# Kernel optimization log

Measured on AMD Instinct MI355X. Metric: run time of the kernel, lower is better.

The kernel has to match this reference:

```python
import jax, jax.numpy as jnp
from jax import lax
import numpy as np

D_MODEL = 1024
BATCH = 1
SEQ = 16384
DEPTH = 2
DEC_BATCH = 128
DEC_SEQ = 4
PAST_LEN = 16384

A_DK = 64
A_DV = 64
A_WIDTH = D_MODEL // 4
A_HEADS = A_WIDTH // A_DK
HGRN_CHUNK = 64
B_WIDTH = D_MODEL // 4
B_GROUPS = 4
CONV_WIDTH = 31
C_HEAD_DIM = 64
C_WIDTH = D_MODEL // 2
C_HEADS = C_WIDTH // C_HEAD_DIM
C_KV_HEADS = C_HEADS // 4
C_GROUP = C_HEADS // C_KV_HEADS
WINDOW = 128
ROPE_THETA = 10000.0
MIX_WIDTH = A_WIDTH + B_WIDTH + C_WIDTH
IN_COLS = 4 * A_WIDTH + 2 * B_WIDTH + C_WIDTH + 2 * C_KV_HEADS * C_HEAD_DIM
D_FF = -(-(8 * D_MODEL) // (3 * 256)) * 256
PLE_DIM = 256
EPS = 1e-6


def _rmsnorm(x, g):
    xf = x.astype(jnp.float32)
    y = xf * lax.rsqrt(jnp.mean(xf * xf, axis=-1, keepdims=True) + EPS)
    return (y * g.astype(jnp.float32)).astype(x.dtype)


def _rope(x, pos):
    half = x.shape[-1] // 2
    inv = ROPE_THETA ** (-jnp.arange(half, dtype=jnp.float32) / half)
    ang = pos[:, None] * inv[None, :]
    cos = jnp.cos(ang)[:, None, :]
    sin = jnp.sin(ang)[:, None, :]
    xf = x.astype(jnp.float32)
    x1, x2 = xf[..., :half], xf[..., half:]
    return jnp.concatenate([x1 * cos - x2 * sin, x2 * cos + x1 * sin], axis=-1).astype(x.dtype)


def _hgrn_chunk(S, xs):
    q, k, v, g = xs
    C = q.shape[1]
    G = jnp.cumsum(g, axis=1)
    causal = jnp.tril(jnp.ones((C, C), dtype=bool))[None, :, :, None, None]
    decay = jnp.exp(jnp.where(causal, G[:, :, None] - G[:, None, :], -jnp.inf))
    att = jnp.einsum('bthk,btshk,bshk->bhts', q, decay, k)
    o = jnp.einsum('bhts,bshv->bthv', att, v) + jnp.einsum('bthk,bhkv->bthv', q * jnp.exp(G), S)
    G_end = G[:, -1]
    S = jnp.exp(G_end)[..., None] * S + jnp.einsum('bshk,bshv->bhkv', k * jnp.exp(G_end[:, None] - G), v)
    return S, o


def _hgrn(S0, q, k, v, g):
    B, T, H, _ = q.shape
    C = min(HGRN_CHUNK, T)
    n = T // C

    def chunks(a):
        return a.reshape(B, n, C, H, a.shape[-1]).swapaxes(0, 1)

    S, o = lax.scan(_hgrn_chunk, S0, (chunks(q), chunks(k), chunks(v), chunks(g)))
    return S, o.swapaxes(0, 1).reshape(B, T, H, -1)


def _conv_module(u, buf, w, b, ln_g, ln_b):
    B, T, Cw = u.shape
    xpad = jnp.concatenate([buf.astype(u.dtype), u], axis=1)
    y = lax.conv_general_dilated(xpad, w[:, None, :].astype(u.dtype), (1,), 'VALID',
                                 dimension_numbers=('NWC', 'WIO', 'NWC'), feature_group_count=Cw)
    y = y.astype(jnp.float32) + b.astype(jnp.float32)
    yg = y.reshape(B, T, B_GROUPS, Cw // B_GROUPS)
    mu = jnp.mean(yg, axis=-1, keepdims=True)
    var = jnp.mean(jnp.square(yg - mu), axis=-1, keepdims=True)
    y = ((yg - mu) * lax.rsqrt(var + EPS)).reshape(B, T, Cw) * ln_g.astype(jnp.float32) + ln_b.astype(jnp.float32)
    return jax.nn.silu(y).astype(u.dtype), xpad[:, -(CONV_WIDTH - 1):]


def _sink_attention(q, k, v, mask, sinks):
    s = jnp.einsum('...qhgd,...khd->...hgqk', q, k).astype(jnp.float32) * (C_HEAD_DIM ** -0.5)
    s = jnp.where(mask[..., None, None, :, :], s, -jnp.inf)
    sink = sinks.astype(jnp.float32).reshape(C_KV_HEADS, C_GROUP)[:, :, None, None]
    m = jnp.maximum(jnp.max(s, axis=-1, keepdims=True), sink)
    p = jnp.exp(s - m)
    p = p / (jnp.sum(p, axis=-1, keepdims=True) + jnp.exp(sink - m))
    return jnp.einsum('...hgqk,...khd->...qhgd', p.astype(v.dtype), v)


def _swa_prompt(q, k, v, sinks):
    B, T = q.shape[:2]
    nb = T // WINDOW
    qb = q.reshape(B, nb, WINDOW, C_KV_HEADS, C_GROUP, C_HEAD_DIM)

    def band(a):
        ab = a.reshape(B, nb, WINDOW, C_KV_HEADS, C_HEAD_DIM)
        prev = jnp.pad(ab[:, :-1], ((0, 0), (1, 0), (0, 0), (0, 0), (0, 0)))
        return jnp.concatenate([prev, ab], axis=2)

    i = jnp.arange(WINDOW)[:, None]
    j = jnp.arange(2 * WINDOW)[None, :]
    rel = WINDOW + i - j
    key_pos = jnp.arange(nb)[:, None, None] * WINDOW - WINDOW + j[None]
    mask = (rel >= 0) & (rel <= WINDOW) & (key_pos >= 0)
    o = _sink_attention(qb, band(k), band(v), mask, sinks)
    return o.reshape(B, T, C_WIDTH)


def _swa_sample(q, k, v, kbuf, vbuf, start, sinks):
    B, T = q.shape[:2]
    w_buf = kbuf.shape[1]
    k_all = jnp.concatenate([kbuf.astype(k.dtype), k], axis=1)
    v_all = jnp.concatenate([vbuf.astype(v.dtype), v], axis=1)
    q_pos = start + jnp.arange(T)
    k_pos = start - w_buf + jnp.arange(w_buf + T)
    rel = q_pos[:, None] - k_pos[None, :]
    mask = (rel >= 0) & (rel <= WINDOW)
    o = _sink_attention(q.reshape(B, T, C_KV_HEADS, C_GROUP, C_HEAD_DIM), k_all, v_all, mask, sinks)
    return o.reshape(B, T, C_WIDTH), k_all[:, -w_buf:], v_all[:, -w_buf:]


def _layer(x, p, start, s_hgrn, conv_buf, kbuf, vbuf, lb, wl):
    (w_in, a_onorm, conv_w, conv_b, conv_ln_g, conv_ln_b, q_norm, k_norm, sinks, w_out,
     norm_mix, norm_ffn, w_gate, w_up, w_down, ple_norm, w_ple_gate, w_ple_proj) = wl
    B, T, _ = x.shape
    f32 = jnp.float32
    z = _rmsnorm(x, norm_mix) @ w_in
    kv_w = C_KV_HEADS * C_HEAD_DIM
    sizes = [A_WIDTH] * 4 + [B_WIDTH] * 2 + [C_WIDTH, kv_w, kv_w]
    aq, af, ai, ag, bu, bg, cq, ck, cv = jnp.split(z, np.cumsum(sizes)[:-1].tolist(), axis=-1)

    def heads(a, d):
        return a.reshape(B, T, -1, d)

    zf = af.astype(f32)
    logf = jnp.logaddexp(jnp.log(lb), jnp.log1p(-lb) + jax.nn.log_sigmoid(zf))
    kin = (1.0 - lb) * jax.nn.sigmoid(-zf)
    if s_hgrn is None:
        s_hgrn = jnp.zeros((B, A_HEADS, A_DK, A_DV), f32)
    s_new, oa = _hgrn(s_hgrn.astype(f32), heads(aq.astype(f32), A_DK), heads(kin, A_DK),
                      heads(ai.astype(f32), A_DV), heads(logf, A_DK))
    oa = _rmsnorm(oa, a_onorm) * jax.nn.silu(heads(ag.astype(f32), A_DV))
    oa = oa.reshape(B, T, A_WIDTH).astype(x.dtype)

    u = bu * jax.nn.sigmoid(bg)
    if conv_buf is None:
        conv_buf = jnp.zeros((B, CONV_WIDTH - 1, B_WIDTH), u.dtype)
    ob, conv_new = _conv_module(u, conv_buf, conv_w, conv_b, conv_ln_g, conv_ln_b)

    pos = start + jnp.arange(T, dtype=f32)
    q = _rope(_rmsnorm(heads(cq, C_HEAD_DIM), q_norm), pos)
    k = _rope(_rmsnorm(heads(ck, C_HEAD_DIM), k_norm), pos)
    v = heads(cv, C_HEAD_DIM)
    if kbuf is None:
        oc = _swa_prompt(q, k, v, sinks)
        k_new, v_new = k[:, -WINDOW:], v[:, -WINDOW:]
    else:
        oc, k_new, v_new = _swa_sample(q, k, v, kbuf, vbuf, start, sinks)

    h = x + jnp.concatenate([oa, ob, oc], axis=-1) @ w_out
    hn = _rmsnorm(h, norm_ffn)
    h = h + (jax.nn.silu(hn @ w_gate) * (hn @ w_up)) @ w_down
    gate = jax.nn.sigmoid(_rmsnorm(h, ple_norm) @ w_ple_gate)
    h = h + gate * (p.astype(h.dtype) @ w_ple_proj)
    return h, s_new, conv_new, k_new, v_new


def setup_inputs(seed: int = 0) -> dict:
    key = jax.random.key(seed)
    ks = jax.random.split(key, 32)
    f32 = jnp.float32
    w_buf = min(WINDOW, PAST_LEN)

    def nrm(k, shape, s):
        return s * jax.random.normal(k, shape, f32)

    return {
        'x_prompt': nrm(ks[0], (BATCH, SEQ, D_MODEL), 1.0),
        'x_sample': nrm(ks[1], (DEC_BATCH, DEC_SEQ, D_MODEL), 1.0),
        'state_hgrn': nrm(ks[2], (DEPTH, DEC_BATCH, A_HEADS, A_DK, A_DV), 0.5),
        'state_conv': nrm(ks[3], (DEPTH, DEC_BATCH, CONV_WIDTH - 1, B_WIDTH), 0.5),
        'cache_swa_k': nrm(ks[4], (DEPTH, DEC_BATCH, w_buf, C_KV_HEADS, C_HEAD_DIM), 1.0),
        'cache_swa_v': nrm(ks[5], (DEPTH, DEC_BATCH, w_buf, C_KV_HEADS, C_HEAD_DIM), 1.0),
        'p_prompt': nrm(ks[6], (DEPTH, BATCH, SEQ, PLE_DIM), 1.0),
        'p_sample': nrm(ks[7], (DEPTH, DEC_BATCH, DEC_SEQ, PLE_DIM), 1.0),
        'a_lower': nrm(ks[8], (DEPTH, A_WIDTH), 1.0),
        'w_in': nrm(ks[9], (DEPTH, D_MODEL, IN_COLS), D_MODEL ** -0.5),
        'a_onorm': 1.0 + nrm(ks[10], (DEPTH, A_DV), 0.05),
        'conv_w': nrm(ks[11], (DEPTH, CONV_WIDTH, B_WIDTH), CONV_WIDTH ** -0.5),
        'conv_b': nrm(ks[12], (DEPTH, B_WIDTH), 0.01),
        'conv_ln_g': 1.0 + nrm(ks[13], (DEPTH, B_WIDTH), 0.05),
        'conv_ln_b': nrm(ks[14], (DEPTH, B_WIDTH), 0.01),
        'q_norm': 1.0 + nrm(ks[15], (DEPTH, C_HEAD_DIM), 0.05),
        'k_norm': 1.0 + nrm(ks[16], (DEPTH, C_HEAD_DIM), 0.05),
        'sinks': nrm(ks[17], (DEPTH, C_HEADS), 0.5),
        'w_out': nrm(ks[18], (DEPTH, MIX_WIDTH, D_MODEL), MIX_WIDTH ** -0.5),
        'norm_mix': 1.0 + nrm(ks[19], (DEPTH, D_MODEL), 0.05),
        'norm_ffn': 1.0 + nrm(ks[20], (DEPTH, D_MODEL), 0.05),
        'w_gate': nrm(ks[21], (DEPTH, D_MODEL, D_FF), D_MODEL ** -0.5),
        'w_up': nrm(ks[22], (DEPTH, D_MODEL, D_FF), D_MODEL ** -0.5),
        'w_down': nrm(ks[23], (DEPTH, D_FF, D_MODEL), D_FF ** -0.5),
        'ple_norm': 1.0 + nrm(ks[24], (DEPTH, D_MODEL), 0.05),
        'w_ple_gate': nrm(ks[25], (DEPTH, D_MODEL, D_MODEL), D_MODEL ** -0.5),
        'w_ple_proj': nrm(ks[26], (DEPTH, PLE_DIM, D_MODEL), PLE_DIM ** -0.5),
    }


def reference(x_prompt, x_sample, state_hgrn, state_conv, cache_swa_k, cache_swa_v, p_prompt, p_sample,
              a_lower, w_in, a_onorm, conv_w, conv_b, conv_ln_g, conv_ln_b, q_norm, k_norm, sinks, w_out,
              norm_mix, norm_ffn, w_gate, w_up, w_down, ple_norm, w_ple_gate, w_ple_proj):
    lbs = jnp.cumsum(jax.nn.softmax(a_lower.astype(jnp.float32), axis=0), axis=0)
    lbs = lbs - lbs[0:1]
    hp, hs = x_prompt, x_sample
    sp_h, sp_c, sp_k, sp_v = [], [], [], []
    ss_h, ss_c, ss_k, ss_v = [], [], [], []
    for l in range(DEPTH):
        wl = (w_in[l], a_onorm[l], conv_w[l], conv_b[l], conv_ln_g[l], conv_ln_b[l], q_norm[l], k_norm[l],
              sinks[l], w_out[l], norm_mix[l], norm_ffn[l], w_gate[l], w_up[l], w_down[l], ple_norm[l],
              w_ple_gate[l], w_ple_proj[l])
        hp, a1, a2, a3, a4 = _layer(hp, p_prompt[l], 0, None, None, None, None, lbs[l], wl)
        hs, b1, b2, b3, b4 = _layer(hs, p_sample[l], PAST_LEN, state_hgrn[l], state_conv[l],
                                    cache_swa_k[l], cache_swa_v[l], lbs[l], wl)
        sp_h.append(a1); sp_c.append(a2); sp_k.append(a3); sp_v.append(a4)
        ss_h.append(b1); ss_c.append(b2); ss_k.append(b3); ss_v.append(b4)
    return (hp, hs,
            jnp.stack(sp_h), jnp.stack(sp_c), jnp.stack(sp_k), jnp.stack(sp_v),
            jnp.stack(ss_h), jnp.stack(ss_c), jnp.stack(ss_k), jnp.stack(ss_v))
```

## Files before the change

### kernel.hip

```cpp
#include <hip/hip_runtime.h>
#include <hip/hip_cooperative_groups.h>
#include <cstdio>
#include <cstdint>
namespace cg = cooperative_groups;
namespace pg8 {
#define PG8_LAS __attribute__((address_space(3)))
typedef unsigned short bf16_t;
typedef short bf16x8 __attribute__((ext_vector_type(8)));
typedef float f32x4 __attribute__((ext_vector_type(4)));
typedef unsigned u32x4 __attribute__((ext_vector_type(4)));
constexpr int BM = 256, BK = 64, HALF = 128, HTB = HALF * BK * 2  , STAGE_BYTES = 8 * HTB, NXCD = 8, WGM = 8;

__host__ __device__ __forceinline__ int lds_byte(int r, int c) { const int st = (r >> 4) * 2 + (c >> 5), rr = r & 15, cc = c & 31, ob = rr * 64 + cc * 2; return st * 1024 + (ob ^ (((ob >> 9) & 1) << 5)); }
__host__ __device__ __forceinline__ void stage_rc(int b, int& R, int& C) { const int st = b / 1024, sb = b % 1024, swz = sb ^ (((sb >> 9) & 1) << 5); R = (st >> 1) * 16 + swz / 64; C = (st & 1) * 32 + (swz % 64) / 2; }
__host__ __device__ __forceinline__ int perm32(int rho) { const int n = rho >> 4, i = rho & 15; return 8 * (i >> 2) + 4 * n + (i & 3); }

struct Unit { int pm, pn; };
struct Gemm { const bf16_t* A; const bf16_t* Bt; int M, N, K; };

struct StaticOrder {
    int nM, nN, nwg, G, c;
    __host__ __device__ void init(int M, int N, int G_, int c_) { nM = M / BM; nN = N / BM; nwg = nM * nN; G = G_; c = c_; }
    __host__ __device__ bool next(int i, Unit& u) const {
        const long L = (long)i * G + c; if (L >= nwg) return false;
// ... 372 lines not shown
        for (int m = 0; m < 4; ++m)
#pragma unroll
            for (int n = 0; n < 2; ++n) acc[m][n] = __builtin_amdgcn_mfma_f32_16x16x32_bf16(a[m], b[n], acc[m][n], 0, 0, 0);
    }
    LAS float* P = (LAS float*)lds + wave * (64 * 33);
    LSYNC();
#pragma unroll
    for (int m = 0; m < 4; ++m)
#pragma unroll
        for (int n = 0; n < 2; ++n)
#pragma unroll
            for (int r = 0; r < 4; ++r) P[(16 * m + 4 * g + r) * 33 + 16 * n + fr] = acc[m][n][r];
    LSYNC();
    const int row = tid >> 3, c4 = (tid & 7) * 4;
    f32x4 v = (f32x4){0.f, 0.f, 0.f, 0.f};
#pragma unroll
    for (int w2 = 0; w2 < 8; ++w2) { const LAS float* q = (const LAS float*)lds + w2 * (64 * 33) + row * 33 + c4; v[0] += q[0]; v[1] += q[1]; v[2] += q[2]; v[3] += q[3]; }
    LSYNC();
    E.apply(r0 + row, c0 + c4, v, tid);
}
struct SEpiRes {
    const bf16_t* res; bf16_t* Ob; float* ss;
    __device__ __forceinline__ void apply(int row, int col, f32x4 v, int tid) const {
        const size_t o = (size_t)row * DM + col; const u32x2 rw = *(const u32x2*)(res + o);
        v[0] += __uint_as_float(rw.x << 16); v[1] += __uint_as_float(rw.x & 0xffff0000u); v[2] += __uint_as_float(rw.y << 16); v[3] += __uint_as_float(rw.y & 0xffff0000u);
        u32x2 w; w.x = cvt_pk_bf16(v[0], v[1]); w.y = cvt_pk_bf16(v[2], v[3]); *(u32x2*)(Ob + o) = w;
        float sq = (v[0] * v[0] + v[1] * v[1]) + (v[2] * v[2] + v[3] * v[3]);
        sq += __shfl_xor(sq, 1); sq += __shfl_xor(sq, 2); sq += __shfl_xor(sq, 4);
        if ((tid & 7) == 0) unsafeAtomicAdd(ss + row, sq);
    }
};
struct SEpiGate {
    bf16_t* Gt; const float* ss;
    __device__ __forceinline__ void apply(int row, int col, f32x4 v, int tid) const {
        const float r = rsqrtf(ss[row] * (1.0f / DM) + EPS);
        u32x2 w; w.x = cvt_pk_bf16(sigmoidf_(v[0] * r), sigmoidf_(v[1] * r)); w.y = cvt_pk_bf16(sigmoidf_(v[2] * r), sigmoidf_(v[3] * r));
        *(u32x2*)(Gt + (size_t)row * DM + col) = w;
    }
};
struct SEpiOut {
    const bf16_t* Gt; const bf16_t* res; float* Y; bf16_t* Ob; float* ss; int final_;
    __device__ __forceinline__ void apply(int row, int col, f32x4 a, int tid) const {
        const size_t o = (size_t)row * DM + col; const u32x2 rw = *(const u32x2*)(res + o), gw = *(const u32x2*)(Gt + o); f32x4 v;
        v[0] = __uint_as_float(rw.x << 16) + __uint_as_float(gw.x << 16) * a[0]; v[1] = __uint_as_float(rw.x & 0xffff0000u) + __uint_as_float(gw.x & 0xffff0000u) * a[1];
        v[2] = __uint_as_float(rw.y << 16) + __uint_as_float(gw.y << 16) * a[2]; v[3] = __uint_as_float(rw.y & 0xffff0000u) + __uint_as_float(gw.y & 0xffff0000u) * a[3];
        if (final_) { *(f32x4*)(Y + o) = v; return; }
        u32x2 w; w.x = cvt_pk_bf16(v[0], v[1]); w.y = cvt_pk_bf16(v[2], v[3]); *(u32x2*)(Ob + o) = w;
        float sq = (v[0] * v[0] + v[1] * v[1]) + (v[2] * v[2] + v[3] * v[3]);
        sq += __shfl_xor(sq, 1); sq += __shfl_xor(sq, 2); sq += __shfl_xor(sq, 4);
        if ((tid & 7) == 0) unsafeAtomicAdd(ss + row, sq);
    }
};

__device__ __forceinline__ void transpose_item(const float* W, int K, int N, const float* gain, bf16_t* WT, int mode, LAS float* scr, int item, int lane) {
    const int nblk = N / 32, kb = item / nblk, nb = item % nblk, k0 = 64 * kb, n0 = 32 * nb;
    { const int kr = lane >> 3, nq = (lane & 7) * 4; f32x4 v[8]; float gv[8];
#pragma unroll
      for (int i = 0; i < 8; ++i) { v[i] = *(const f32x4*)(W + (size_t)(k0 + 8 * i + kr) * N + n0 + nq); gv[i] = gain ? gain[k0 + 8 * i + kr] : 1.0f; }
#pragma unroll
      for (int i = 0; i < 8; ++i) { LAS float* d = scr + (8 * i + kr) * 33 + nq; d[0] = v[i][0] * gv[i]; d[1] = v[i][1] * gv[i]; d[2] = v[i][2] * gv[i]; d[3] = v[i][3] * gv[i]; } }
    LDS_WAIT(); asm volatile("" ::: "memory");
    const int drow0 = (mode == 0) ? n0 : (256 * (n0 >> 7) + (n0 & 127) + (mode == 2 ? 128 : 0));
    const int c = lane & 7;
#pragma unroll
    for (int j = 0; j < 4; ++j) { const int n = (lane >> 3) + 8 * j; const LAS float* s = scr + (8 * c) * 33 + n;
        u32x4 o; o.x = cvt_pk_bf16(s[0 * 33], s[1 * 33]); o.y = cvt_pk_bf16(s[2 * 33], s[3 * 33]); o.z = cvt_pk_bf16(s[4 * 33], s[5 * 33]); o.w = cvt_pk_bf16(s[6 * 33], s[7 * 33]);
        *(u32x4*)(WT + (size_t)(drow0 + n) * K + k0 + 8 * c) = o; }
    LDS_WAIT(); asm volatile("" ::: "memory");
}

struct Args { const float* in[27]; float* out; unsigned char* ws; };
constexpr int PT_OFF = 131072 + 1024;
__device__ __forceinline__ int opaque(int x) { asm volatile("" : "+v"(x)); return x; }
__device__ __forceinline__ int lane_id_opaque() { unsigned m_ = ~0u; asm volatile("" : "+s"(m_)); return (int)__builtin_amdgcn_mbcnt_hi(m_, __builtin_amdgcn_mbcnt_lo(m_, 0u)); }
__device__ __forceinline__ const float* ptf(LAS unsigned char* lds, int i) {
    const unsigned long long v = ((LAS const unsigned long long*)(lds + PT_OFF))[i];
    const unsigned lo = __builtin_amdgcn_readfirstlane((unsigned)v), hi = __builtin_amdgcn_readfirstlane((unsigned)(v >> 32));
    return (const float*)(((unsigned long long)hi << 32) | lo);
}
#define IN(i) ptf(lds, (i))
#define OUTP ((float*)ptf(lds, 27))
#define WSP ((unsigned char*)ptf(lds, 28))

__device__ __forceinline__ void prologue(LAS unsigned char* lds, int wv) {
    { unsigned z_ = 0; asm volatile("" : "+s"(z_)); lds += z_; }
    int wave_ = wv; asm volatile("" : "+s"(wave_)); const int wave = wave_, lane = lane_id_opaque(), tid = wave * 64 + lane;
    const int G = gridDim.x, bid = blockIdx.x, gw = bid * 8 + wave, NGW = G * 8, gtid = bid * 512 + tid, NT = G * 512;
    unsigned char* ws = WSP;
    LAS float* scr = (LAS float*)(lds + wave * 16384);
    constexpr int I_IN = (DM / 64) * (INC / 32), I_SQ = (DM / 64) * (DM / 32), I_GU = (DM / 64) * (DFF / 32), I_D = (DFF / 64) * (DM / 32), I_PP = (PLE / 64) * (DM / 32);
    constexpr int I_LAYER = I_IN + I_SQ + 2 * I_GU + I_D + I_SQ + I_PP;
#pragma unroll 1
    for (int it = gw; it < 2 * I_LAYER; it += NGW) {
        const int l = it / I_LAYER; int r = it % I_LAYER;
        unsigned char* wl = ws + WS_W + (size_t)l * W_LAYER;
        if (r < I_IN) { transpose_item(IN(9) + (size_t)l * DM * INC, DM, INC, IN(19) + l * DM, (bf16_t*)(wl + W_IN), 0, scr, r, lane); continue; } r -= I_IN;
        if (r < I_SQ) { transpose_item(IN(18) + (size_t)l * DM * DM, DM, DM, nullptr, (bf16_t*)(wl + W_OUT), 0, scr, r, lane); continue; } r -= I_SQ;
        if (r < I_GU) { transpose_item(IN(21) + (size_t)l * DM * DFF, DM, DFF, IN(20) + l * DM, (bf16_t*)(wl + W_GU), 1, scr, r, lane); continue; } r -= I_GU;
        if (r < I_GU) { transpose_item(IN(22) + (size_t)l * DM * DFF, DM, DFF, IN(20) + l * DM, (bf16_t*)(wl + W_GU), 2, scr, r, lane); continue; } r -= I_GU;
        if (r < I_D) { transpose_item(IN(23) + (size_t)l * DFF * DM, DFF, DM, nullptr, (bf16_t*)(wl + W_D), 0, scr, r, lane); continue; } r -= I_D;
        if (r < I_SQ) { transpose_item(IN(25) + (size_t)l * DM * DM, DM, DM, IN(24) + l * DM, (bf16_t*)(wl + W_PG), 0, scr, r, lane); continue; } r -= I_SQ;
        transpose_item(IN(26) + (size_t)l * PLE * DM, PLE, DM, nullptr, (bf16_t*)(wl + W_PP), 0, scr, r, lane);
    }
    float* ss = (float*)(ws + WS_SS);
    bf16_t* bufA = (bf16_t*)(ws + WS_BUFA);
    const float* xP = IN(0); const float* xS = IN(1);
#pragma unroll 1
    for (int m0 = gw; m0 < MT; m0 += 2 * NGW) {
        f32x4 v[2][4];
#pragma unroll
        for (int q = 0; q < 2; ++q) { const int m = (m0 + q * NGW < MT) ? m0 + q * NGW : m0; const float* xr = (m < TP) ? xP + (size_t)m * DM : xS + (size_t)(m - TP) * DM;
#pragma unroll
            for (int j = 0; j < 4; ++j) v[q][j] = ((const f32x4*)xr)[lane + 64 * j]; }
#pragma unroll
        for (int q = 0; q < 2; ++q) { const int m = (m0 + q * NGW < MT) ? m0 + q * NGW : m0; float s = 0.f;
#pragma unroll
            for (int j = 0; j < 4; ++j) s += (v[q][j][0] * v[q][j][0] + v[q][j][1] * v[q][j][1]) + (v[q][j][2] * v[q][j][2] + v[q][j][3] * v[q][j][3]);
            s = wave_sum(s); if (lane == 0) ss[m] = s;
#pragma unroll
            for (int j = 0; j < 4; ++j) { u32x2 w; w.x = cvt_pk_bf16(v[q][j][0], v[q][j][1]); w.y = cvt_pk_bf16(v[q][j][2], v[q][j][3]); ((u32x2*)(bufA + (size_t)m * DM))[lane + 64 * j] = w; } }
    }
    float* rc = (float*)(ws + WS_ROPE); float* rs = rc + (size_t)NPOS * 32;
#pragma unroll 1
    for (int idx = gtid; idx < NPOS * 32; idx += NT) {
        const int pos = idx >> 5, d = idx & 31;
        const double inv = exp2(-(double)d * (13.287712379549449 / 32.0));
        double rev = (double)pos * inv * 0.15915494309189535; rev -= rint(rev);
        const float fr = (float)rev;
        rc[idx] = __builtin_amdgcn_cosf(fr); rs[idx] = __builtin_amdgcn_sinf(fr);
    }
    if (gtid < 256) { float* lb = (float*)(ws + WS_LB); const float* al = IN(8); const float a0 = al[gtid], a1 = al[256 + gtid]; lb[gtid] = 0.f; lb[256 + gtid] = 1.0f / (1.0f + expf(a0 - a1)); }
#pragma unroll 1
    for (int idx = gtid; idx < 5 * MT; idx += NT) ss[MT + idx] = 0.f;
}

__device__ __forceinline__ void hgrn_gates(float z, float lb, float& logf_, float& kin) {
    const float e = __expf(-fabsf(z));
    const float inv = __builtin_amdgcn_rcpf(1.0f + e);
    const float big = inv, small = e * inv;
    const float sp = (z >= 0.f) ? big : small;
    const float sn = (z >= 0.f) ? small : big;
    kin = (1.0f - lb) * sn;
    if (lb > 0.f) logf_ = __logf(lb + (1.0f - lb) * sp);
    else logf_ = fminf(z, 0.f) - __logf(1.0f + e);
}

#define HGRN_G(zbase, lbv, tot) \
    float Gl[8], kin[8]; float Gend = 0.f, Gref = 0.f; { float run = 0.f; \
    _Pragma("unroll") for (int i = 0; i < 8; ++i) { float g; hgrn_gates(bf2f((zbase)[(size_t)(8 * wave + i) * INC + ZF]), lbv, g, kin[i]); run += g; Gl[i] = run; } \
    (tot)[wave * 64 + lane] = run; LSYNC(); float off = 0.f; \
    _Pragma("unroll") for (int w2 = 0; w2 < 8; ++w2) { const float t = (tot)[w2 * 64 + lane]; if (w2 < wave) off += t; if (w2 < 4) Gref += t; Gend += t; } \
    _Pragma("unroll") for (int i = 0; i < 8; ++i) Gl[i] += off; }

#define HGRN_G2(zf, lbv, tot) \
    float Gl[8], kin[8]; float Gend = 0.f, Gref = 0.f; { float run = 0.f; \
    _Pragma("unroll") for (int i = 0; i < 8; ++i) { float g; hgrn_gates((zf)[i], lbv, g, kin[i]); run += g; Gl[i] = run; } \
    (tot)[wave * 64 + lane] = run; LSYNC(); float off = 0.f; \
    _Pragma("unroll") for (int w2 = 0; w2 < 8; ++w2) { const float t = (tot)[w2 * 64 + lane]; if (w2 < wave) off += t; if (w2 < 4) Gref += t; Gend += t; } \
    _Pragma("unroll") for (int i = 0; i < 8; ++i) Gl[i] += off; }
__device__ __forceinline__ void hgrn_ds_item(const unsigned (&zfu)[8], const unsigned (&vi)[8], const float* lbp, float* dS, float* dvec, LAS unsigned char* lds, int c, int h, int tid, int lane, int wave) {
    LAS bf16_t* KTt = (LAS bf16_t*)lds;
    LAS bf16_t* Vt = KTt + 64 * 72;
    LAS float* TOT = (LAS float*)(Vt + 64 * 72);
    float zf[8];
#pragma unroll
    for (int i = 0; i < 8; ++i) zf[i] = __uint_as_float(zfu[i] << 16);
    const float lbv = lbp[h * 64 + lane];
    LSYNC();
    HGRN_G2(zf, lbv, TOT)
    { float kt[8];
#pragma unroll
      for (int i = 0; i < 8; ++i) kt[i] = kin[i] * __expf(Gend - Gl[i]);
      u32x4 kw; kw.x = cvt_pk_bf16(kt[0], kt[1]); kw.y = cvt_pk_bf16(kt[2], kt[3]); kw.z = cvt_pk_bf16(kt[4], kt[5]); kw.w = cvt_pk_bf16(kt[6], kt[7]);
      u32x4 vw; vw.x = vi[0] | (vi[1] << 16); vw.y = vi[2] | (vi[3] << 16); vw.z = vi[4] | (vi[5] << 16); vw.w = vi[6] | (vi[7] << 16);
      *(LAS u32x4*)(KTt + lane * 72 + 8 * wave) = kw; *(LAS u32x4*)(Vt + lane * 72 + 8 * wave) = vw; }
    if (wave == 0) dvec[(c * 4 + h) * 64 + lane] = __expf(Gend);
    LSYNC();
    const int fr = lane & 15, g = lane >> 4, kt4 = wave >> 1, vt0 = 2 * (wave & 1);
    f32x4 acc[2] = {(f32x4){0.f, 0.f, 0.f, 0.f}, (f32x4){0.f, 0.f, 0.f, 0.f}};
#pragma unroll
    for (int ks = 0; ks < 2; ++ks) {
        const bf16x8 kb = *(const LAS bf16x8*)(KTt + (16 * kt4 + fr) * 72 + 32 * ks + 8 * g);
#pragma unroll
        for (int n = 0; n < 2; ++n) { const bf16x8 va = *(const LAS bf16x8*)(Vt + (16 * (vt0 + n) + fr) * 72 + 32 * ks + 8 * g);
            acc[n] = __builtin_amdgcn_mfma_f32_16x16x32_bf16(va, kb, acc[n], 0, 0, 0); }
    }
// ... 341 lines not shown
        const f32x4 k0 = *(const f32x4*)kr, k1 = *(const f32x4*)(kr + 4), v0 = *(const f32x4*)vr, v1 = *(const f32x4*)(vr + 4);
        u32x4 w; w.x = cvt_pk_bf16(k0[0], k0[1]); w.y = cvt_pk_bf16(k0[2], k0[3]); w.z = cvt_pk_bf16(k1[0], k1[1]); w.w = cvt_pk_bf16(k1[2], k1[3]);
        *(LAS u32x4*)(Kl + j * KSTR + c8) = w;
        const float vf[8] = {v0[0], v0[1], v0[2], v0[3], v1[0], v1[1], v1[2], v1[3]};
#pragma unroll
        for (int e = 0; e < 8; ++e) Vt[(c8 + e) * VSTR + j] = (bf16_t)(cvt_pk_bf16(vf[e], 0.f) & 0xffffu);
        if (j >= 4) { float* ok = ssk + (size_t)(j - 4) * 128 + kvh * 64 + c8; float* ov = ssv + (size_t)(j - 4) * 128 + kvh * 64 + c8;
            *(f32x4*)ok = k0; *(f32x4*)(ok + 4) = k1; *(f32x4*)ov = v0; *(f32x4*)(ov + 4) = v1; }
    }
    if (tid < 16) {
        const int t = tid >> 2, g = tid & 3, j = 128 + t; const size_t m = (size_t)TP + 4 * b + t;
        float x1[8], x2[8];
        NORM_ROPE(z + m * INC + ZCK + kvh * 64, kn, TP + t, g, 1, 2, x1, x2);
        u32x4 w0, w1; w0.x = cvt_pk_bf16(x1[0], x1[1]); w0.y = cvt_pk_bf16(x1[2], x1[3]); w0.z = cvt_pk_bf16(x1[4], x1[5]); w0.w = cvt_pk_bf16(x1[6], x1[7]);
        w1.x = cvt_pk_bf16(x2[0], x2[1]); w1.y = cvt_pk_bf16(x2[2], x2[3]); w1.z = cvt_pk_bf16(x2[4], x2[5]); w1.w = cvt_pk_bf16(x2[6], x2[7]);
        *(LAS u32x4*)(Kl + j * KSTR + 8 * g) = w0; *(LAS u32x4*)(Kl + j * KSTR + 32 + 8 * g) = w1;
        float* o = ssk + (size_t)(j - 4) * 128 + kvh * 64;
        *(f32x4*)(o + 8 * g) = (f32x4){x1[0], x1[1], x1[2], x1[3]}; *(f32x4*)(o + 8 * g + 4) = (f32x4){x1[4], x1[5], x1[6], x1[7]};
        *(f32x4*)(o + 32 + 8 * g) = (f32x4){x2[0], x2[1], x2[2], x2[3]}; *(f32x4*)(o + 32 + 8 * g + 4) = (f32x4){x2[4], x2[5], x2[6], x2[7]};
    }
    if (tid >= 64 && tid < 64 + 32) {
        const int t = (tid - 64) >> 3, c8 = ((tid - 64) & 7) * 8, j = 128 + t; const size_t m = (size_t)TP + 4 * b + t;
        const u32x4 w = *(const u32x4*)(z + m * INC + ZCV + kvh * 64 + c8);
        Vt[(c8 + 0) * VSTR + j] = (bf16_t)(w.x & 0xffffu); Vt[(c8 + 1) * VSTR + j] = (bf16_t)(w.x >> 16);
        Vt[(c8 + 2) * VSTR + j] = (bf16_t)(w.y & 0xffffu); Vt[(c8 + 3) * VSTR + j] = (bf16_t)(w.y >> 16);
        Vt[(c8 + 4) * VSTR + j] = (bf16_t)(w.z & 0xffffu); Vt[(c8 + 5) * VSTR + j] = (bf16_t)(w.z >> 16);
        Vt[(c8 + 6) * VSTR + j] = (bf16_t)(w.w & 0xffffu); Vt[(c8 + 7) * VSTR + j] = (bf16_t)(w.w >> 16);
        float f[8]; UNPACK8(w, f); float* o = ssv + (size_t)(j - 4) * 128 + kvh * 64 + c8;
        *(f32x4*)o = (f32x4){f[0], f[1], f[2], f[3]}; *(f32x4*)(o + 4) = (f32x4){f[4], f[5], f[6], f[7]};
    }
    if (tid >= 128 && tid < 128 + 12 * 8) { const int j = 132 + ((tid - 128) >> 3), c8 = ((tid - 128) & 7) * 8; *(LAS u32x4*)(Kl + j * KSTR + c8) = (u32x4){0u, 0u, 0u, 0u}; }
    for (int idx = tid; idx < 64 * 28; idx += 512) Vt[(idx / 28) * VSTR + 132 + (idx % 28)] = 0;
    LSYNC();
    if (wave == 0) {
        const int q = lane & 15, hg = q >> 2, t = q & 3, hq = kvh * 4 + hg; const size_t m = (size_t)TP + 4 * b + t;
        bf16x8 q0, q1;
        LOAD_QFRAG(z + m * INC + ZCQ + hq * 64, TP + t, q0, q1);
        attn_qtile(Kl, Vt, q0, q1, t, 0, 0, sinks[hq], mix + m * DM + 512 + hq * 64, lane);
    }
}

#define PHASE_HEAD { unsigned z_ = 0; asm volatile("" : "+s"(z_)); lds += z_; } int wave_ = wv; asm volatile("" : "+s"(wave_)); const int wave = wave_, lane = lane_id_opaque(), tid = wave * 64 + lane; const int G = gridDim.x, bid = blockIdx.x; unsigned char* ws = WSP; (void)lane; (void)wave; (void)G; (void)bid; (void)ws;
#define SSP(k) ((float*)(ws + WS_SS) + (size_t)(k) * MT)
#define WL(off) ((const bf16_t*)(ws + WS_W + (size_t)l * W_LAYER + (off)))

struct G1Order {
    pg8::StaticOrder so; unsigned* cnt; int c;
    __device__ __forceinline__ bool next(int i, Unit& u) const {
        if (c >= 64 && c < 82) { if (i == 0) { const int s = c - 64; u.pm = 64 + s / 9; u.pn = s % 9; return true; } return so.next(i - 1, u); }
        return so.next(i, u);
    }
    __device__ __forceinline__ void a_ready(const Unit&) const {}
    __device__ __forceinline__ void done(const Unit& u) const {
        if (u.pm >= 64) {
            asm volatile("s_waitcnt vmcnt(0)" ::: "memory");
            __builtin_amdgcn_fence(__ATOMIC_RELEASE, "agent");
            asm volatile("s_waitcnt vmcnt(0)" ::: "memory");
            if (lane_id_opaque() == 0) __hip_atomic_fetch_add(cnt, 1u, __ATOMIC_RELAXED, __HIP_MEMORY_SCOPE_AGENT);
        }
    }
};
__device__ __forceinline__ void phase_g1(LAS unsigned char* lds, int l, int wv) {
    PHASE_HEAD
    unsigned* cnt = (unsigned*)(ws + WS_CTL) + 8192 + 64 * l;
    { pg8::Gemm g{(const bf16_t*)(ws + WS_BUFA), WL(W_IN), MT, INC, DM}; G1Order S; S.so.init(TP, INC, G, bid); S.cnt = cnt; S.c = bid;
      EpiZ E{(bf16_t*)(ws + WS_ZACT), INC, SSP(3 * l)}; pg8::gemm_phase<EpiZ, G1Order, true, true>(lds, g, S, E, wv); }
    if (bid >= 82) {
        if (tid == 0) { unsigned sp = 0; while (__hip_atomic_load(cnt, __ATOMIC_RELAXED, __HIP_MEMORY_SCOPE_AGENT) < 144u) { __builtin_amdgcn_s_sleep(4); if (++sp > (1u << 22)) break; }
            __builtin_amdgcn_fence(__ATOMIC_ACQUIRE, "agent"); asm volatile("s_waitcnt vmcnt(0)" ::: "memory"); }
        __syncthreads();
        const bf16_t* z = (const bf16_t*)(ws + WS_ZACT); bf16_t* bufB = (bf16_t*)(ws + WS_BUFB);
        const float* lbp = (const float*)(ws + WS_LB) + l * 256;
        const float* rope_c = (const float*)(ws + WS_ROPE); const float* rope_s = rope_c + (size_t)NPOS * 32;
        float* out = OUTP;
#pragma unroll 1
        for (int it = bid - 82; it < 640; it += G - 82) {
            int r = it;
            if (r < 256) { const int b = r >> 1, hp = r & 1; const size_t so = ((size_t)(l * 128 + b) * 4) * 4096;
                hgrn_sample_item(z, lbp, IN(2) + so, out + O_SSH + so, IN(10) + l * 64, bufB, lds, b, hp, tid, lane, wave); continue; } r -= 256;
            if (r < 128) { conv_sample_item(z, IN(3) + (size_t)l * 128 * 7680, IN(11) + l * 31 * 256, IN(12) + l * 256, IN(13) + l * 256, IN(14) + l * 256, bufB, out + O_SSC + (size_t)l * 128 * 7680, lds, r, tid, lane, wave); continue; } r -= 128;
            { const int b = r >> 1, kvh = r & 1; const size_t co = (size_t)(l * 128 + b) * 16384;
              attn_sample_item(z, IN(4) + co, IN(5) + co, IN(15) + l * 64, IN(16) + l * 64, IN(17) + l * 8, rope_c, rope_s, bufB, out + O_SSK + co, out + O_SSV + co, lds, b, kvh, tid, lane, wave); }
        }
    }
}
__device__ __forceinline__ void phase_mix_a(LAS unsigned char* lds, int l, int wv) {
    PHASE_HEAD
    const bf16_t* z = (const bf16_t*)(ws + WS_ZACT); bf16_t* bufB = (bf16_t*)(ws + WS_BUFB);
    const float* lbp = (const float*)(ws + WS_LB) + l * 256; float* dvec = (float*)(ws + WS_DVEC); float* dS = (float*)(ws + WS_DS);
    const float* rope_c = (const float*)(ws + WS_ROPE); const float* rope_s = rope_c + (size_t)NPOS * 32;
    float* out = OUTP;
#pragma unroll 1
    for (int it = bid; it < 1024; it += G) {
        unsigned czf[8], cvi[8];
        const bf16_t* zb = z + (size_t)(64 * (it >> 2) + 8 * wave) * INC + (it & 3) * 64 + lane;
#pragma unroll
        for (int i = 0; i < 8; ++i) { czf[i] = zb[(size_t)i * INC + ZF]; cvi[i] = zb[(size_t)i * INC + ZI]; }
        hgrn_ds_item(czf, cvi, lbp, dS, dvec, lds, it >> 2, it & 3, tid, lane, wave);
    }
#pragma unroll 1
    for (int it = bid; it < 512; it += G) {
        int r = it;
        if (r < 256) { attn_prompt_item(z, IN(15) + l * 64, IN(16) + l * 64, IN(17) + l * 8, rope_c, rope_s, bufB, out + O_SPK + (size_t)l * 16384, out + O_SPV + (size_t)l * 16384, lds, r >> 1, r & 1, tid, lane, wave); continue; } r -= 256;
        conv_prompt_item(z, IN(11) + l * 31 * 256, IN(12) + l * 256, IN(13) + l * 256, IN(14) + l * 256, bufB, out + O_SPC + (size_t)l * 7680, lds, r, tid, lane, wave);
    }
}
__device__ __forceinline__ void phase_scan(LAS unsigned char* lds, int l, int wv) {
    PHASE_HEAD
    if (bid < 256) {
        float* dS = (float*)(ws + WS_DS); const float* dvec = (const float*)(ws + WS_DVEC);
        const int e = 64 * bid + lane, h = e >> 12, k = (e >> 6) & 63;
        LAS float* X = (LAS float*)lds;
        float v[32], d[32];
#pragma unroll
        for (int j = 0; j < 32; ++j) { const int c = 32 * wave + j; v[j] = dS[(size_t)c * 16384 + e]; d[j] = dvec[(c * 4 + h) * 64 + k]; }
        float A = 0.f, P = 1.f;
#pragma unroll
        for (int j = 0; j < 32; ++j) { const float t = v[j]; v[j] = A; A = d[j] * A + t; const float pd = d[j]; d[j] = P; P *= pd; }
        LSYNC();
        X[(wave * 2 + 0) * 64 + lane] = P; X[(wave * 2 + 1) * 64 + lane] = A;
        LSYNC();
        float S = 0.f;
#pragma unroll
        for (int w2 = 0; w2 < 8; ++w2) { const float p2 = X[(w2 * 2 + 0) * 64 + lane], a2 = X[(w2 * 2 + 1) * 64 + lane]; if (w2 < wave) S = p2 * S + a2; }
#pragma unroll
        for (int j = 0; j < 32; ++j) dS[(size_t)(32 * wave + j) * 16384 + e] = d[j] * S + v[j];
        if (wave == 7) OUTP[O_SPH + (size_t)l * 16384 + e] = P * S + A;
    }
}
__device__ __forceinline__ void phase_mix_c(LAS unsigned char* lds, int l, int wv) {
    PHASE_HEAD
    const bf16_t* z = (const bf16_t*)(ws + WS_ZACT); bf16_t* bufB = (bf16_t*)(ws + WS_BUFB);
    const float* lbp = (const float*)(ws + WS_LB) + l * 256; const float* dS = (const float*)(ws + WS_DS);
    const float* onorm = IN(10) + l * 64;
#pragma unroll 1
    for (int it = bid; it < 512; it += G) hgrn_out_item(z, lbp, dS, onorm, bufB, lds, it >> 1, it & 1, tid, lane, wave);
}
__device__ __forceinline__ void phase_g2(LAS unsigned char* lds, int l, int wv) {
    PHASE_HEAD
    bf16_t* bufA = (bf16_t*)(ws + WS_BUFA);
    pg8::Gemm g{(const bf16_t*)(ws + WS_BUFB), WL(W_OUT), TP, DM, DM}; pg8::StaticOrder S; S.init(TP, DM, G, bid);
    EpiRes E{bufA, bufA, SSP(3 * l + 1)};
    pg8::gemm_phase<EpiRes, pg8::StaticOrder, true, true>(lds, g, S, E, wv);
    SEpiRes SE{bufA + (size_t)TP * DM, bufA + (size_t)TP * DM, SSP(3 * l + 1) + TP};
    small_gemm(lds, (const bf16_t*)(ws + WS_BUFB) + (size_t)TP * DM, WL(W_OUT), DM, SE, bid, tid, lane, wave);
}
__device__ __forceinline__ void phase_g3(LAS unsigned char* lds, int l, int wv) {
    PHASE_HEAD
    pg8::Gemm g{(const bf16_t*)(ws + WS_BUFA), WL(W_GU), MT, 2 * DFF, DM}; pg8::StaticOrder S; S.init(MT, 2 * DFF, G, bid);
    EpiGU E{(bf16_t*)(ws + WS_ZACT), SSP(3 * l + 1)}; pg8::gemm_phase<EpiGU, pg8::StaticOrder, true, true>(lds, g, S, E, wv);
    if (bid >= 172) {
        bf16_t* pbl = (bf16_t*)(ws + WS_PB) + (size_t)l * MT * PLE;
        const float* pP = IN(6) + (size_t)l * TP * PLE; const float* pS = IN(7) + (size_t)l * NSM * PLE;
        const int gw2 = (bid - 172) * 8 + wave, NGW2 = (G - 172) * 8;
#pragma unroll 1
        for (int m0 = gw2; m0 < MT; m0 += 8 * NGW2) {
            f32x4 v[8];
#pragma unroll
            for (int q = 0; q < 8; ++q) { const int m = (m0 + q * NGW2 < MT) ? m0 + q * NGW2 : m0;
                const float* src = (m < TP) ? pP + (size_t)m * PLE : pS + (size_t)(m - TP) * PLE; v[q] = ((const f32x4*)src)[lane]; }
#pragma unroll
            for (int q = 0; q < 8; ++q) { const int m = (m0 + q * NGW2 < MT) ? m0 + q * NGW2 : m0;
                u32x2 w; w.x = cvt_pk_bf16(v[q][0], v[q][1]); w.y = cvt_pk_bf16(v[q][2], v[q][3]); ((u32x2*)(pbl + (size_t)m * PLE))[lane] = w; }
        }
    }
}
__device__ __forceinline__ void phase_g4(LAS unsigned char* lds, int l, int wv) {
    PHASE_HEAD
    const bf16_t* bufA = (const bf16_t*)(ws + WS_BUFA); bf16_t* bufB = (bf16_t*)(ws + WS_BUFB);
    pg8::Gemm g{(const bf16_t*)(ws + WS_ZACT), WL(W_D), TP, DM, DFF}; pg8::StaticOrder S; S.init(TP, DM, G, bid);
    EpiRes E{bufA, bufB, SSP(3 * l + 2)}; pg8::gemm_phase<EpiRes, pg8::StaticOrder, true, true>(lds, g, S, E, wv);
    SEpiRes SE{bufA + (size_t)TP * DM, bufB + (size_t)TP * DM, SSP(3 * l + 2) + TP};
    small_gemm(lds, (const bf16_t*)(ws + WS_ZACT) + (size_t)TP * DFF, WL(W_D), DFF, SE, bid, tid, lane, wave);
}
__device__ __forceinline__ void phase_g5a(LAS unsigned char* lds, int l, int wv) {
    PHASE_HEAD
    pg8::Gemm g{(const bf16_t*)(ws + WS_BUFB), WL(W_PG), TP, DM, DM}; pg8::StaticOrder S; S.init(TP, DM, G, bid);
    EpiGate E{(bf16_t*)(ws + WS_ZACT), SSP(3 * l + 2)}; pg8::gemm_phase<EpiGate, pg8::StaticOrder, true, true>(lds, g, S, E, wv);
    SEpiGate SE{(bf16_t*)(ws + WS_ZACT) + (size_t)TP * DM, SSP(3 * l + 2) + TP};
    small_gemm(lds, (const bf16_t*)(ws + WS_BUFB) + (size_t)TP * DM, WL(W_PG), DM, SE, bid, tid, lane, wave);
}
__device__ __forceinline__ void phase_g5b(LAS unsigned char* lds, int l, int wv) {
    PHASE_HEAD
    const bf16_t* gt = (const bf16_t*)(ws + WS_ZACT); const bf16_t* bufB = (const bf16_t*)(ws + WS_BUFB); bf16_t* bufA = (bf16_t*)(ws + WS_BUFA); float* Y = OUTP + O_Y;
    pg8::Gemm g{(const bf16_t*)(ws + WS_PB) + (size_t)l * MT * PLE, WL(W_PP), TP, DM, PLE}; pg8::StaticOrder S; S.init(TP, DM, G, bid);
    EpiOut E{gt, bufB, Y, bufA, SSP(3), l}; pg8::gemm_phase<EpiOut, pg8::StaticOrder, true, true>(lds, g, S, E, wv);
    SEpiOut SE{gt + (size_t)TP * DM, bufB + (size_t)TP * DM, Y + (size_t)TP * DM, bufA + (size_t)TP * DM, SSP(3) + TP, l};
    small_gemm(lds, (const bf16_t*)(ws + WS_PB) + ((size_t)l * MT + TP) * PLE, WL(W_PP), PLE, SE, bid, tid, lane, wave);
}

__global__ void __launch_bounds__(512, 2) fwd_kernel(Args a) {
    extern __shared__ __attribute__((aligned(16))) unsigned char lds_raw[];
    LAS unsigned char* lds = (LAS unsigned char*)lds_raw;
    volatile LAS unsigned* MISC = (volatile LAS unsigned*)(lds + MISC_OFF);
    if (threadIdx.x < 32) MISC[threadIdx.x] = 0u;
    if (threadIdx.x == 0) {
        LAS unsigned long long* PT = (LAS unsigned long long*)(lds + PT_OFF);
#pragma unroll
        for (int i = 0; i < 27; ++i) PT[i] = (unsigned long long)a.in[i];
        PT[27] = (unsigned long long)a.out; PT[28] = (unsigned long long)a.ws;
    }
    __syncthreads();
    const int wv = __builtin_amdgcn_readfirstlane(threadIdx.x >> 6);
    XcdBarrier bar = xcd_barrier_post((unsigned*)(WSP + WS_CTL), MISC + 8); bar.wv = wv;
    prologue(lds, wv);
    if (gridDim.x == 0x7fffffffu) cg::this_grid().sync();
    xcd_barrier(bar);
#define LAYER(l) do { \
        phase_g1(lds, l, wv); xcd_barrier(bar); \
        phase_mix_a(lds, l, wv); xcd_barrier(bar); \
        phase_scan(lds, l, wv); xcd_barrier(bar); \
        phase_mix_c(lds, l, wv); xcd_barrier(bar); \
        phase_g2(lds, l, wv); xcd_barrier(bar); \
        phase_g3(lds, l, wv); xcd_barrier(bar); \
        phase_g4(lds, l, wv); xcd_barrier(bar); \
        phase_g5a(lds, l, wv); \
        phase_g5b(lds, l, wv); } while (0)
    LAYER(0);
    xcd_barrier(bar);
    LAYER(1);
}

extern "C" void kernel_launch(void* const* d_in, const int* in_sizes, int n_in, void* d_out, int out_size, void* d_ws, size_t ws_size, hipStream_t stream) {
    static int grid = 0;
    if (grid == 0) {
        if (n_in != 27 || ws_size < WS_END) { fprintf(stderr, "kernel_launch: unexpected n_in %d / ws %zu\n", n_in, ws_size); grid = -1; return; }
        int dev = 0, cus = 0, per_cu = 0;
        hipGetDevice(&dev); hipDeviceGetAttribute(&cus, hipDeviceAttributeMultiprocessorCount, dev);
        if (hipFuncSetAttribute((const void*)fwd_kernel, hipFuncAttributeMaxDynamicSharedMemorySize, LDS_BYTES) != hipSuccess) { fprintf(stderr, "kernel_launch: hipFuncSetAttribute failed\n"); grid = -1; return; }
        hipOccupancyMaxActiveBlocksPerMultiprocessor(&per_cu, (const void*)fwd_kernel, 512, LDS_BYTES);
        (void)hipGetLastError();
        if (per_cu < 1) { fprintf(stderr, "kernel_launch: occupancy query says %d blocks per CU\n", per_cu); }
        grid = cus;
    }
    if (grid < 0) return;
    hipMemsetAsync((char*)d_ws + WS_CTL, 0, CTL_BYTES, stream);
    Args a{};
    for (int i = 0; i < 27; ++i) a.in[i] = (const float*)d_in[i];
    a.out = (float*)d_out; a.ws = (unsigned char*)d_ws;
    void* args[] = {&a};
    hipError_t e = hipLaunchCooperativeKernel((const void*)fwd_kernel, dim3(grid), dim3(512), args, LDS_BYTES, stream);
    if (e != hipSuccess) fprintf(stderr, "cooperative launch failed: %s (grid %d)\n", hipGetErrorString(e), grid);
}
```

Baseline: 1.252 ms.

## Defer weight conversion into idle blocks of later phases to overlap with GEMMs

The prologue previously transposed and converted every weight matrix for both layers up front. Now it converts only the layer-0 in/out/gate-up weights and layer-1's output/gate-up weights. The remaining down, PLE-gate and PLE-proj weights are converted by spare blocks during the sample-mixing phase of each layer, and layer-1's input projection by spare blocks in phase_g3 of layer 0. This shortens the serial prologue by hiding conversion work behind phases where some blocks are idle. It relies on those deferred conversions finishing before a grid sync that precedes their use, which is a correctness risk if the phase ordering does not guarantee it.

```diff
diff --git a/kernel.hip b/kernel.hip
--- a/kernel.hip
+++ b/kernel.hip
@@ -478,26 +478,28 @@
 #define OUTP ((float*)ptf(lds, 27))
 #define WSP ((unsigned char*)ptf(lds, 28))
 
+constexpr int CI_OUT = (DM / 64) * (INC / 32), CI_GG = CI_OUT + (DM / 64) * (DM / 32), CI_GU = CI_GG + (DM / 64) * (DFF / 32), CI_D = CI_GU + (DM / 64) * (DFF / 32),
+              CI_PG = CI_D + (DFF / 64) * (DM / 32), CI_PP = CI_PG + (DM / 64) * (DM / 32), CI_LAYER = CI_PP + (PLE / 64) * (DM / 32);
+__device__ __forceinline__ void convert_item(LAS unsigned char* lds, unsigned char* ws, LAS float* scr, int it, int lane) {
+    const int l = it / CI_LAYER; int r = it - l * CI_LAYER;
+    const float* W; const float* gain = nullptr; int K = DM, N = DM, mode = 0; size_t woff;
+    if (r < CI_OUT) { W = IN(9) + (size_t)l * DM * INC; N = INC; gain = IN(19) + l * DM; woff = W_IN; }
+    else if (r < CI_GG) { r -= CI_OUT; W = IN(18) + (size_t)l * DM * DM; woff = W_OUT; }
+    else if (r < CI_GU) { r -= CI_GG; W = IN(21) + (size_t)l * DM * DFF; N = DFF; gain = IN(20) + l * DM; woff = W_GU; mode = 1; }
+    else if (r < CI_D) { r -= CI_GU; W = IN(22) + (size_t)l * DM * DFF; N = DFF; gain = IN(20) + l * DM; woff = W_GU; mode = 2; }
+    else if (r < CI_PG) { r -= CI_D; W = IN(23) + (size_t)l * DFF * DM; K = DFF; woff = W_D; }
+    else if (r < CI_PP) { r -= CI_PG; W = IN(25) + (size_t)l * DM * DM; gain = IN(24) + l * DM; woff = W_PG; }
+    else { r -= CI_PP; W = IN(26) + (size_t)l * PLE * DM; K = PLE; woff = W_PP; }
+    transpose_item(W, K, N, gain, (bf16_t*)(ws + WS_W + (size_t)l * W_LAYER + woff), mode, scr, r, lane);
+}
 __device__ __forceinline__ void prologue(LAS unsigned char* lds, int wv) {
     { unsigned z_ = 0; asm volatile("" : "+s"(z_)); lds += z_; }
     int wave_ = wv; asm volatile("" : "+s"(wave_)); const int wave = wave_, lane = lane_id_opaque(), tid = wave * 64 + lane;
     const int G = gridDim.x, bid = blockIdx.x, gw = bid * 8 + wave, NGW = G * 8, gtid = bid * 512 + tid, NT = G * 512;
     unsigned char* ws = WSP;
     LAS float* scr = (LAS float*)(lds + wave * 16384);
-    constexpr int I_IN = (DM / 64) * (INC / 32), I_SQ = (DM / 64) * (DM / 32), I_GU = (DM / 64) * (DFF / 32), I_D = (DFF / 64) * (DM / 32), I_PP = (PLE / 64) * (DM / 32);
-    constexpr int I_LAYER = I_IN + I_SQ + 2 * I_GU + I_D + I_SQ + I_PP;
-#pragma unroll 1
-    for (int it = gw; it < 2 * I_LAYER; it += NGW) {
-        const int l = it / I_LAYER; int r = it % I_LAYER;
-        unsigned char* wl = ws + WS_W + (size_t)l * W_LAYER;
-        if (r < I_IN) { transpose_item(IN(9) + (size_t)l * DM * INC, DM, INC, IN(19) + l * DM, (bf16_t*)(wl + W_IN), 0, scr, r, lane); continue; } r -= I_IN;
-        if (r < I_SQ) { transpose_item(IN(18) + (size_t)l * DM * DM, DM, DM, nullptr, (bf16_t*)(wl + W_OUT), 0, scr, r, lane); continue; } r -= I_SQ;
-        if (r < I_GU) { transpose_item(IN(21) + (size_t)l * DM * DFF, DM, DFF, IN(20) + l * DM, (bf16_t*)(wl + W_GU), 1, scr, r, lane); continue; } r -= I_GU;
-        if (r < I_GU) { transpose_item(IN(22) + (size_t)l * DM * DFF, DM, DFF, IN(20) + l * DM, (bf16_t*)(wl + W_GU), 2, scr, r, lane); continue; } r -= I_GU;
-        if (r < I_D) { transpose_item(IN(23) + (size_t)l * DFF * DM, DFF, DM, nullptr, (bf16_t*)(wl + W_D), 0, scr, r, lane); continue; } r -= I_D;
-        if (r < I_SQ) { transpose_item(IN(25) + (size_t)l * DM * DM, DM, DM, IN(24) + l * DM, (bf16_t*)(wl + W_PG), 0, scr, r, lane); continue; } r -= I_SQ;
-        transpose_item(IN(26) + (size_t)l * PLE * DM, PLE, DM, nullptr, (bf16_t*)(wl + W_PP), 0, scr, r, lane);
-    }
+#pragma unroll 1
+    for (int k = gw; k < CI_D + (CI_D - CI_OUT); k += NGW) convert_item(lds, ws, scr, (k < CI_D) ? k : (CI_LAYER + CI_OUT + (k - CI_D)), lane);
     float* ss = (float*)(ws + WS_SS);
     bf16_t* bufA = (bf16_t*)(ws + WS_BUFA);
     const float* xP = IN(0); const float* xS = IN(1);
@@ -1005,6 +1007,10 @@
             { const int b = r >> 1, kvh = r & 1; const size_t co = (size_t)(l * 128 + b) * 16384;
               attn_sample_item(z, IN(4) + co, IN(5) + co, IN(15) + l * 64, IN(16) + l * 64, IN(17) + l * 8, rope_c, rope_s, bufB, out + O_SSK + co, out + O_SSV + co, lds, b, kvh, tid, lane, wave); }
         }
+        LSYNC();
+        { LAS float* scr = (LAS float*)(lds + wave * 16384);
+#pragma unroll 1
+          for (int k = (bid - 82) * 8 + wave; k < CI_LAYER - CI_D; k += (G - 82) * 8) convert_item(lds, ws, scr, l * CI_LAYER + CI_D + k, lane); }
     }
 }
 __device__ __forceinline__ void phase_mix_a(LAS unsigned char* lds, int l, int wv) {
@@ -1086,6 +1092,9 @@
             for (int q = 0; q < 8; ++q) { const int m = (m0 + q * NGW2 < MT) ? m0 + q * NGW2 : m0;
                 u32x2 w; w.x = cvt_pk_bf16(v[q][0], v[q][1]); w.y = cvt_pk_bf16(v[q][2], v[q][3]); ((u32x2*)(pbl + (size_t)m * PLE))[lane] = w; }
         }
+        if (l == 0) { LAS float* scr = (LAS float*)(lds + wave * 16384);
+#pragma unroll 1
+            for (int k = (bid - 172) * 8 + wave; k < CI_OUT; k += (G - 172) * 8) convert_item(lds, ws, scr, CI_LAYER + k, lane); }
     }
 }
 __device__ __forceinline__ void phase_g4(LAS unsigned char* lds, int l, int wv) {
```

Result: no change. 1.250 ms (-0.2%).
